# Kernel tuning notes

Hardware: AMD Instinct MI355X
Metric: run time of the kernel (lower is better)

## Reference

```python
"""Hybrid chunk-causal streaming-encoder trunk: DEPTH layers of
  x += W_out( sum_i sigmoid(gate_i(h)) * W_br_i(mixer_i(h)) ),  h = RMSNorm(x)
  x += SwiGLU(RMSNorm(x))
followed by a final RMSNorm. Three parallel token mixers share one combined input projection:
  A: differential attention (chunk-causal block mask + shared T5 relative bias)
  B: chunked band attention over own + 8 previous chunks with clipped relative bias
  C: forgetting attention (per-frame causal, cumulative log-forget bias)
Input  x: (BATCH, SEQ, D_MODEL) float32
Output  : (BATCH, SEQ, D_MODEL)
"""
import math
import jax, jax.numpy as jnp
from jax import lax

D_MODEL = 1024
BATCH = 2
SEQ = 16384
DEPTH = 2

CHUNK = 64
Q_BLOCK = 128
HEAD_DIM = 64
A_HEADS = 4
A_VDIM = 2 * HEAD_DIM
B_HEADS = 8
B_LEFT_CHUNKS = 8
B_BAND = (B_LEFT_CHUNKS + 1) * CHUNK
B_REL_CLIP = 128
C_HEADS = 8
T5_BUCKETS = 32
T5_MAX_DIST = 2048

N_BRANCH = 3
A_QK_W = A_HEADS * 2 * HEAD_DIM
A_V_W = A_HEADS * A_VDIM
B_W = B_HEADS * HEAD_DIM
C_W = C_HEADS * HEAD_DIM
IN_WIDTH = 2 * A_QK_W + A_V_W + 3 * B_W + 3 * C_W + C_HEADS + N_BRANCH * D_MODEL
D_FF = -(-8 * D_MODEL // (3 * 256)) * 256
RMS_EPS = 1e-6
NEG_INF = -1e30


def _split_points():
    widths = [A_QK_W, A_QK_W, A_V_W, B_W, B_W, B_W, C_W, C_W, C_W, C_HEADS, N_BRANCH * D_MODEL]
    pts, acc = [], 0
    for w in widths[:-1]:
        acc += w
        pts.append(acc)
    return pts


def _rmsnorm(x, g):
    xf = x.astype(jnp.float32)
    y = xf * lax.rsqrt(jnp.mean(xf * xf, axis=-1, keepdims=True) + RMS_EPS)
    return (y * g.astype(jnp.float32)).astype(x.dtype)


def _t5_bucket(rel):
    nb = T5_BUCKETS // 2
    max_exact = nb // 2
    n = jnp.abs(rel)
    nf = jnp.maximum(n, 1).astype(jnp.float32)
    large = max_exact + (jnp.log(nf / max_exact) / math.log(T5_MAX_DIST / max_exact) * (nb - max_exact)).astype(jnp.int32)
    large = jnp.minimum(large, nb - 1)
    return jnp.where(rel > 0, nb, 0) + jnp.where(n < max_exact, n, large)


def _diff_attention(q, k, v, t5_table, lam, lam_init, subln_g):
    b_, s_, h_ = q.shape[0], q.shape[1], q.shape[2]
    n_blk = s_ // Q_BLOCK
    scale = HEAD_DIM ** -0.5
    k_pos = jnp.arange(s_)
    k_chunk = k_pos // CHUNK
    qb = q.reshape(b_, n_blk, Q_BLOCK, h_, 2, HEAD_DIM).swapaxes(0, 1)

    def step(args):
        q_blk, i = args
        q_pos = i * Q_BLOCK + jnp.arange(Q_BLOCK)
        allowed = k_chunk[None, :] <= (q_pos // CHUNK)[:, None]
        bias = jnp.moveaxis(t5_table[_t5_bucket(k_pos[None, :] - q_pos[:, None])], -1, 0)
        s = jnp.einsum("bqhmd,bkhmd->bhmqk", q_blk, k).astype(jnp.float32) * scale
        s = jnp.where(allowed, s + bias.astype(jnp.float32)[None, :, None], NEG_INF)
        p = jax.nn.softmax(s, axis=-1)
        a = p[:, :, 0] - lam * p[:, :, 1]
        return jnp.einsum("bhqk,bkhe->bqhe", a.astype(v.dtype), v)

    o = lax.map(step, (qb, jnp.arange(n_blk)))
    o = o.swapaxes(0, 1).reshape(b_, s_, h_, A_VDIM)
    o = _rmsnorm(o, subln_g) * (1.0 - lam_init)
    return o.reshape(b_, s_, h_ * A_VDIM)


def _chunk_band_attention(q, k, v, rel_table):
    b_, s_, h_, d_ = q.shape
    n_chunk = s_ // CHUNK
    pad = B_LEFT_CHUNKS * CHUNK
    scale = d_ ** -0.5
    kp = jnp.pad(k, ((0, 0), (pad, 0), (0, 0), (0, 0)))
    vp = jnp.pad(v, ((0, 0), (pad, 0), (0, 0), (0, 0)))
    qi = jnp.arange(CHUNK)
    kj = jnp.arange(B_BAND)
    rel = jnp.clip((kj[None, :] - pad) - qi[:, None], -B_REL_CLIP, CHUNK - 1) + B_REL_CLIP
    bias = jnp.moveaxis(rel_table[rel], -1, 0).astype(jnp.float32)
    qc = q.reshape(b_, n_chunk, CHUNK, h_, d_).swapaxes(0, 1)

    def step(args):
        q_c, c = args
        start = c * CHUNK
        k_band = lax.dynamic_slice_in_dim(kp, start, B_BAND, axis=1)
        v_band = lax.dynamic_slice_in_dim(vp, start, B_BAND, axis=1)
        valid = (start - pad + kj) >= 0
        s = jnp.einsum("bqhd,bkhd->bhqk", q_c, k_band).astype(jnp.float32) * scale
        s = jnp.where(valid, s + bias, NEG_INF)
        p = jax.nn.softmax(s, axis=-1)
        return jnp.einsum("bhqk,bkhd->bqhd", p.astype(v.dtype), v_band)

    o = lax.map(step, (qc, jnp.arange(n_chunk)))
    return o.swapaxes(0, 1).reshape(b_, s_, h_ * d_)


def _forgetting_attention(q, k, v, log_f):
    b_, s_, h_, d_ = q.shape
    n_blk = s_ // Q_BLOCK
    scale = d_ ** -0.5
    c = jnp.cumsum(log_f, axis=1)
    c_k = c.transpose(0, 2, 1)
    k_pos = jnp.arange(s_)
    qb = q.reshape(b_, n_blk, Q_BLOCK, h_, d_).swapaxes(0, 1)
    cb = c.reshape(b_, n_blk, Q_BLOCK, h_).swapaxes(0, 1)

    def step(args):
        q_blk, c_blk, i = args
        q_pos = i * Q_BLOCK + jnp.arange(Q_BLOCK)
        causal = k_pos[None, :] <= q_pos[:, None]
        s = jnp.einsum("bqhd,bkhd->bhqk", q_blk, k).astype(jnp.float32) * scale
        s = s + c_blk.transpose(0, 2, 1)[..., None] - c_k[:, :, None, :]
        s = jnp.where(causal, s, NEG_INF)
        p = jax.nn.softmax(s, axis=-1)
        return jnp.einsum("bhqk,bkhd->bqhd", p.astype(v.dtype), v)

    o = lax.map(step, (qb, cb, jnp.arange(n_blk)))
    return o.swapaxes(0, 1).reshape(b_, s_, h_ * d_)


def setup_inputs(seed: int = 0) -> dict:
    key = jax.random.key(seed)
    ks = jax.random.split(key, 20)
    f32 = jnp.float32
    nrm = lambda k, shape, s: jax.random.normal(k, shape, f32) * s
    return {
        "x": nrm(ks[0], (BATCH, SEQ, D_MODEL), 1.0),
        "norm_mix_g": 1.0 + nrm(ks[1], (DEPTH, D_MODEL), 0.05),
        "w_in": nrm(ks[2], (DEPTH, D_MODEL, IN_WIDTH), D_MODEL ** -0.5),
        "b_forget": jax.random.uniform(ks[3], (DEPTH, C_HEADS), f32, 2.0, 6.0),
        "diff_lambda": nrm(ks[4], (DEPTH, 4, HEAD_DIM), 0.1),
        "diff_subln_g": 1.0 + nrm(ks[5], (DEPTH, A_VDIM), 0.05),
        "t5_table": nrm(ks[6], (T5_BUCKETS, A_HEADS), 0.5),
        "b_rel_table": nrm(ks[7], (DEPTH, B_REL_CLIP + CHUNK, B_HEADS), 0.5),
        "w_br_a": nrm(ks[8], (DEPTH, A_V_W, D_MODEL), A_V_W ** -0.5),
        "w_br_b": nrm(ks[9], (DEPTH, B_W, D_MODEL), B_W ** -0.5),
        "w_br_c": nrm(ks[10], (DEPTH, C_W, D_MODEL), C_W ** -0.5),
        "w_out": nrm(ks[11], (DEPTH, D_MODEL, D_MODEL), D_MODEL ** -0.5),
        "norm_ffn_g": 1.0 + nrm(ks[12], (DEPTH, D_MODEL), 0.05),
        "w_gate_up": nrm(ks[13], (DEPTH, D_MODEL, 2 * D_FF), D_MODEL ** -0.5),
        "w_down": nrm(ks[14], (DEPTH, D_FF, D_MODEL), D_FF ** -0.5),
        "final_norm_g": 1.0 + nrm(ks[15], (D_MODEL,), 0.05),
    }


def reference(x, norm_mix_g, w_in, b_forget, diff_lambda, diff_subln_g, t5_table, b_rel_table,
              w_br_a, w_br_b, w_br_c, w_out, norm_ffn_g, w_gate_up, w_down, final_norm_g):
    b_, s_, _ = x.shape
    splits = _split_points()
    for l in range(DEPTH):
        h = _rmsnorm(x, norm_mix_g[l])
        proj = h @ w_in[l]
        a_q, a_k, a_v, b_q, b_k, b_v, c_q, c_k, c_v, c_f, gates = jnp.split(proj, splits, axis=-1)

        lam_init = 0.8 - 0.6 * math.exp(-0.3 * l)
        lp = diff_lambda[l].astype(jnp.float32)
        lam = jnp.exp(jnp.sum(lp[0] * lp[1])) - jnp.exp(jnp.sum(lp[2] * lp[3])) + lam_init
        o_a = _diff_attention(a_q.reshape(b_, s_, A_HEADS, 2, HEAD_DIM),
                              a_k.reshape(b_, s_, A_HEADS, 2, HEAD_DIM),
                              a_v.reshape(b_, s_, A_HEADS, A_VDIM),
                              t5_table, lam, lam_init, diff_subln_g[l])

        o_b = _chunk_band_attention(b_q.reshape(b_, s_, B_HEADS, HEAD_DIM),
                                    b_k.reshape(b_, s_, B_HEADS, HEAD_DIM),
                                    b_v.reshape(b_, s_, B_HEADS, HEAD_DIM),
                                    b_rel_table[l])

        log_f = jax.nn.log_sigmoid((c_f + b_forget[l]).astype(jnp.float32))
        o_c = _forgetting_attention(c_q.reshape(b_, s_, C_HEADS, HEAD_DIM),
                                    c_k.reshape(b_, s_, C_HEADS, HEAD_DIM),
                                    c_v.reshape(b_, s_, C_HEADS, HEAD_DIM),
                                    log_f)

        g = jax.nn.sigmoid(gates.astype(jnp.float32)).astype(x.dtype).reshape(b_, s_, N_BRANCH, D_MODEL)
        merged = (g[:, :, 0] * (o_a @ w_br_a[l])
                  + g[:, :, 1] * (o_b @ w_br_b[l])
                  + g[:, :, 2] * (o_c @ w_br_c[l]))
        x = x + merged @ w_out[l]

        h = _rmsnorm(x, norm_ffn_g[l])
        gt, up = jnp.split(h @ w_gate_up[l], 2, axis=-1)
        x = x + (jax.nn.silu(gt) * up) @ w_down[l]
    return _rmsnorm(x, final_norm_g)
```

## Files before the change

kernel.hip:

```cpp
#include <hip/hip_runtime.h>
#include <hip/hip_cooperative_groups.h>
#include <hip/hip_bf16.h>
#include <cstdio>
#include <cstdint>
#include <cmath>
namespace cg = cooperative_groups;

#ifndef PH_MASK
#define PH_MASK 0x1ff
#endif
#ifndef MK_ONE_LAUNCH
#define MK_ONE_LAUNCH 1
#endif

#define LAS __attribute__((address_space(3)))
#define DI __device__ __forceinline__
typedef unsigned short bf16_t;
typedef short bf16x8 __attribute__((ext_vector_type(8)));
typedef short s16x4 __attribute__((ext_vector_type(4)));
typedef float f32x4 __attribute__((ext_vector_type(4)));
typedef float f32x16 __attribute__((ext_vector_type(16)));
typedef unsigned u32x4 __attribute__((ext_vector_type(4)));
typedef unsigned u32x2 __attribute__((ext_vector_type(2)));
typedef float f32x2_t __attribute__((ext_vector_type(2)));
// ... 308 lines not shown
                    *(u32x4*)(XB + o2) = w;
                    ss += ((x0[0] * x0[0] + x0[1] * x0[1]) + (x0[2] * x0[2] + x0[3] * x0[3])) + ((x1[0] * x1[0] + x1[1] * x1[1]) + (x1[2] * x1[2] + x1[3] * x1[3])); }
                ss += __shfl_xor(ss, 16); ss += __shfl_xor(ss, 32);
                if (fq == 0) atomicAdd(rssn + row, (unsigned)(fminf(ss, 4.0e6f) * 256.0f + 0.5f)); } }
    }
};
struct EpiSwiglu {
    static constexpr bool PERM = true, FUSE = false;
    bf16_t* H; const float* rss;
    __device__ __forceinline__ void operator()(AccRef acc, const Unit& u, int wr, int wc, int fr, int fq) const {
        const int row0 = u.pm * BM + wr * 64 + fr, col0 = u.pn * 128 + wc * 32 + 8 * fq;
#pragma unroll
        for (int ai = 0; ai < 2; ++ai)
#pragma unroll
            for (int m = 0; m < 4; ++m) { const int row = row0 + ai * HALF + m * 16; const float rs = rstd_of(rss, row);
                float hv[8];
#pragma unroll
                for (int n = 0; n < 2; ++n)
#pragma unroll
                    for (int j = 0; j < 4; ++j) { const float gt = acc[ai][0][m][n][j] * rs, up = acc[ai][1][m][n][j] * rs; hv[n * 4 + j] = gt * sigmoidf_(gt) * up; }
                u32x4 w; w.x = cvt_pk_bf16(hv[0], hv[1]); w.y = cvt_pk_bf16(hv[2], hv[3]); w.z = cvt_pk_bf16(hv[4], hv[5]); w.w = cvt_pk_bf16(hv[6], hv[7]);
                *(u32x4*)(H + (size_t)row * DFF + col0) = w; }
    }
};
}

namespace att {
constexpr int SLOT = 33792;
constexpr int NSLOT = 4, OFF_TAB = NSLOT * SLOT, TAB_BYTES = 8704, OFF_UNIT = OFF_TAB + TAB_BYTES, OFF_VOTE = OFF_UNIT + 64, LDS_BYTES = OFF_VOTE + 128;
typedef LAS const char* lds_cptr;
typedef short v4i16_t __attribute__((ext_vector_type(4)));

DI void glds16(const void* gsrc, unsigned lds_dst) { unsigned keep;
    asm volatile("s_mov_b32 %0, m0\n\ts_mov_b32 m0, %2\n\ts_nop 0\n\tglobal_load_lds_dwordx4 %1, off\n\ts_mov_b32 m0, %0" : "=&s"(keep) : "v"(gsrc), "s"(lds_dst) : "memory"); }
DI unsigned cvtpk(float lo, float hi) { f32x2_t v = {lo, hi}; bf16x2_t b = __builtin_convertvector(v, bf16x2_t); return __builtin_bit_cast(unsigned, b); }
DI s16x4 vtr(lds_cptr p) { return __builtin_bit_cast(s16x4, __builtin_amdgcn_ds_read_tr16_b64_v4i16((LAS v4i16_t*)p)); }
DI float max3f(float a, float b, float c) { float r; asm("v_max3_f32 %0, %1, %2, %3" : "=v"(r) : "v"(a), "v"(b), "v"(c)); return r; }
DI float swapmax(float m) { auto rr = __builtin_amdgcn_permlane32_swap(__float_as_uint(m), __float_as_uint(m), false, false); return fmaxf(__uint_as_float(rr[0]), __uint_as_float(rr[1])); }
DI float swapsum(float m) { auto rr = __builtin_amdgcn_permlane32_swap(__float_as_uint(m), __float_as_uint(m), false, false); return __uint_as_float(rr[0]) + __uint_as_float(rr[1]); }
DI void store_pair16(bf16_t* p_even, int hi, u32x2 a, u32x2 b, bool dry) {
    auto rx = __builtin_amdgcn_permlane32_swap(a.x, b.x, false, false); auto ry = __builtin_amdgcn_permlane32_swap(a.y, b.y, false, false);
    const u32x4 w = (u32x4){(unsigned)rx[0], (unsigned)ry[0], (unsigned)rx[1], (unsigned)ry[1]};
    if (!dry) *(u32x4*)(p_even + 8 * hi) = w;
}
#define ATT_WAIT_BAR() asm volatile("s_waitcnt vmcnt(0) lgkmcnt(0)\n\ts_barrier" ::: "memory")
#define ATT_WAIT_BAR_N(N) asm volatile("s_waitcnt vmcnt(" #N ") lgkmcnt(0)\n\ts_barrier" ::: "memory")

struct Params {
    bf16_t* Qp; const bf16_t* Kp; const bf16_t* Vp; const float* CK; const bf16_t* KX;
    const float* t5; const float* relb; const float* dlam; const float* subg; float lam_init;
    unsigned* counter; const unsigned* order; const unsigned* nrm;
};

template <int KIND> DI void attn_unit(const Params& P, int b, int h, int qb, char* shm, float lam, bool dry = false) {
    constexpr int NDB = (KIND == 0) ? 4 : 2;
    const int tid = opaque_tid(), lane = tid & 63, r32 = lane & 31, hi = lane >> 5; const int wid = __builtin_amdgcn_readfirstlane(tid >> 6);
    const long rowbase = (long)b * SEQ;
    int qrow0, qoff, T_lo, T_hi, wt_lo, wt_hi; const int m = wid >> 2;
    if (KIND == 0) { qrow0 = qb * 128 + 32 * (wid & 3); qoff = h * 128 + m * 64; T_lo = 0; T_hi = 2 * qb + 1; wt_lo = 0; wt_hi = 2 * qb + ((wid & 3) >> 1); }
    else if (KIND == 1) { qrow0 = qb * 256 + 32 * wid; qoff = 512 + h * 64; const int cq = 4 * qb + (wid >> 1); T_lo = 4 * qb - 8 < 0 ? 0 : 4 * qb - 8; T_hi = 4 * qb + 3; wt_lo = cq - 8 < 0 ? 0 : cq - 8; wt_hi = cq; }
    else { qrow0 = qb * 256 + 32 * wid; qoff = 1024 + h * 64; T_lo = 0; T_hi = 4 * qb + 3; wt_lo = 0; wt_hi = 4 * qb + (wid >> 1); }
    const int kvoff = (KIND == 0) ? h * 128 : qoff;
    const unsigned lds0 = (unsigned)(uintptr_t)shm;
    const lds_cptr shm3 = (lds_cptr)shm;
    const int hk = kvoff >> 6, vb0 = kvoff >> 5;
    const bf16_t* ksrc = P.Kp + ((size_t)(b * 24 + hk) * 256) * 4096 + wid * 512 + lane * 8;
    const bf16_t* vsrc0 = P.Vp + ((size_t)(b * 48 + vb0 + (wid >> 2)) * 256) * 2048 + (wid & 3) * 512 + lane * 8;
    const bf16_t* kxsrc = P.KX + ((size_t)(b * 8 + h) * SEQ + lane) * 8;
#define ATT_DMA(t, so) do { const unsigned sb_ = lds0 + (so); \
        glds16(ksrc + (size_t)(t) * 4096, (unsigned)__builtin_amdgcn_readfirstlane(sb_ + wid * 1024)); \
        if (KIND == 0) glds16(ksrc + (size_t)(t) * 4096 + (size_t)256 * 4096, (unsigned)__builtin_amdgcn_readfirstlane(sb_ + 8192 + wid * 1024)); \
        glds16(vsrc0 + (size_t)(t) * 2048, (unsigned)__builtin_amdgcn_readfirstlane(sb_ + 16384 + wid * 1024)); \
        if (KIND == 0) glds16(vsrc0 + (size_t)(t) * 2048 + (size_t)2 * 256 * 2048, (unsigned)__builtin_amdgcn_readfirstlane(sb_ + 16384 + 8192 + wid * 1024)); \
        if (KIND == 2 && wid == 0) glds16(kxsrc + (size_t)(t) * 64 * 8, (unsigned)__builtin_amdgcn_readfirstlane(sb_ + 32768)); } while (0)
    float cb = 0.f;
    if (KIND == 0) { cb = P.t5[15 * 4 + h] * LOG2E;
        for (int i = tid; i < 2175; i += 512) { const int rel = i - 2111; const int n = rel < 0 ? -rel : rel;
            int lg = 36 - __builtin_clz((unsigned)(n | 1)); lg = lg > 15 ? 15 : lg; int idx = n < 8 ? n : lg; idx += rel > 0 ? 16 : 0;
            *(LAS float*)(shm3 + OFF_TAB + i * 4) = P.t5[idx * 4 + h] * LOG2E - cb; } }
    if (KIND == 1) { cb = P.relb[h] * LOG2E;
        if (tid < 255) { int idx = tid - 191; idx = idx < -128 ? -128 : idx; *(LAS float*)(shm3 + OFF_TAB + tid * 4) = P.relb[(idx + 128) * 8 + h] * LOG2E - cb; } }
    const int NT = T_hi - T_lo + 1;
#define ATT_TILE(i) ((KIND == 2) ? T_hi - (i) : T_lo + (i))
    ATT_DMA(ATT_TILE(0), 0);
    if (NT > 1) ATT_DMA(ATT_TILE(1), SLOT);
    if (NT > 2) ATT_DMA(ATT_TILE(2), 2 * SLOT);
    bf16x8 qr[4];
    { const bf16_t* qp = P.Qp + (rowbase + qrow0 + r32) * PITCH + qoff + hi * 8;
#pragma unroll
      for (int d0 = 0; d0 < 4; ++d0) qr[d0] = *(const bf16x8*)(qp + d0 * 16); }
    float qkmax = 0.f;
    if (KIND == 2) { cb = P.CK[(size_t)(b * 8 + h) * SEQ + qrow0 + r32]; const unsigned* np = P.nrm + (b * 8 + h) * 4; qkmax = (sqrtf(__uint_as_float(np[0]) * __uint_as_float(np[2])) + sqrtf(__uint_as_float(np[1]) * __uint_as_float(np[3]))) * 1.001f + 0.01f; }
    asm volatile("" : "+v"(qr[0]), "+v"(qr[1]), "+v"(qr[2]), "+v"(qr[3]), "+v"(cb), "+v"(qkmax));
    bf16x8 ones = (bf16x8){0, 0, 0, 0, 0, 0, 0, 0}; if (KIND == 2 && hi == 0) { ones[0] = 0x3F80; ones[1] = 0x3F80; ones[2] = 0x3F80; }
    float mhat = 0.f, lsum = 0.f; f32x16 o[NDB]; f32x16 negm;
#pragma unroll
    for (int i = 0; i < NDB; ++i) o[i] = f32x16{};
#pragma unroll
    for (int r = 0; r < 16; ++r) negm[r] = cb;
    const int vlane = ((lane >> 4) & 1) * 32 + (lane & 3) * 8 + (4 * hi + ((lane & 15) >> 2)) * 64;
    LAS unsigned* vote = (LAS unsigned*)(shm3 + OFF_VOTE);
    if (KIND == 2 && tid < 32) vote[tid] = 0u;
    ATT_WAIT_BAR();
    int sc = 0, sd = 3 * SLOT;
    int nt_eff = NT;
#define SBAR() __builtin_amdgcn_sched_barrier(0)
#define PIN(x) asm volatile("" : "+v"(x))
#define MF(a_, b_, c_) __builtin_amdgcn_mfma_f32_32x32x16_bf16(a_, b_, c_, 0, 0, 0)
#define EX(v) __builtin_amdgcn_exp2f(v)
#define ATT_KLD(so_, h_) do { const lds_cptr kb_ = shm3 + (so_) + ((KIND == 0) ? m * 8192 : 0) + hi * 1024 + r32 * 16 + (h_) * 4096; \
        kf[0] = *(const LAS bf16x8*)(kb_); kf[1] = *(const LAS bf16x8*)(kb_ + 512); kf[2] = *(const LAS bf16x8*)(kb_ + 2048); kf[3] = *(const LAS bf16x8*)(kb_ + 2560); } while (0)
#define ATT_XLD(so_) do { if (KIND == 2) { const lds_cptr xb_ = shm3 + (so_) + 32768 + r32 * 16; x0 = *(const LAS bf16x8*)(xb_); x1 = *(const LAS bf16x8*)(xb_ + 512); if (hi) { x0 = (bf16x8){0, 0, 0, 0, 0, 0, 0, 0}; x1 = x0; } } } while (0)
#define ATT_FIX(P0, P1, t_) do { const int tt_ = (t_); \
        if (KIND == 0 && (tt_ * 64 + 63 - qrow0) > -2048) { const lds_cptr tp = shm3 + OFF_TAB + (tt_ * 64 - qrow0 - r32 + 4 * hi + 2111) * 4; \
            _Pragma("unroll") for (int r = 0; r < 16; ++r) { P0[r] += *(LAS const float*)(tp + 4 * ((r & 3) + 8 * (r >> 2))); P1[r] += *(LAS const float*)(tp + 4 * ((r & 3) + 8 * (r >> 2) + 32)); } } \
        if (KIND == 1 && tt_ >= (qrow0 >> 6) - 2) { const lds_cptr tp = shm3 + OFF_TAB + (tt_ * 64 - qrow0 - r32 + 4 * hi + 191) * 4; \
            _Pragma("unroll") for (int r = 0; r < 16; ++r) { P0[r] += *(LAS const float*)(tp + 4 * ((r & 3) + 8 * (r >> 2))); P1[r] += *(LAS const float*)(tp + 4 * ((r & 3) + 8 * (r >> 2) + 32)); } } \
        if (KIND == 2 && tt_ == wt_hi) { const int ql = (qrow0 & 63) + r32; \
            _Pragma("unroll") for (int r = 0; r < 16; ++r) { const int kv = (r & 3) + 8 * (r >> 2) + 4 * hi; if (kv > ql) P0[r] = -INFINITY; if (kv + 32 > ql) P1[r] = -INFINITY; } } \
        if (tt_ < wt_lo || tt_ > wt_hi) { _Pragma("unroll") for (int r = 0; r < 16; ++r) { P0[r] = -INFINITY; P1[r] = -INFINITY; } } } while (0)
#define ATT_DECIDE(P0, P1, rm_) do { if (__any((rm_) > 6.0f)) { const float dl = fmaxf((rm_), 0.f); mhat += dl; const float f = EX(-dl); lsum *= f; \
            _Pragma("unroll") for (int r = 0; r < 16; ++r) { P0[r] -= dl; P1[r] -= dl; negm[r] -= dl; } \
            _Pragma("unroll") for (int i2 = 0; i2 < NDB; ++i2) _Pragma("unroll") for (int r = 0; r < 16; ++r) o[i2][r] *= f; } } while (0)
#define ATT_STEP_BAR(i) do { if ((i) >= 1 && (i) + 2 < NT) { if (KIND == 0) ATT_WAIT_BAR_N(4); else if (KIND == 2 && wid == 0) ATT_WAIT_BAR_N(3); else ATT_WAIT_BAR_N(2); } else ATT_WAIT_BAR(); \
        if ((i) + 3 < NT) ATT_DMA(ATT_TILE((i) + 3), sd); \
        if (KIND == 2 && (i) >= 1) { const u32x4 v0 = *(const LAS u32x4*)(vote + 8 * (((i) - 1) & 3)), v1 = *(const LAS u32x4*)(vote + 8 * (((i) - 1) & 3) + 4); \
            if ((v0.x & v0.y & v0.z & v0.w & v1.x & v1.y & v1.z & v1.w) != 0u && (i) + 1 < nt_eff) nt_eff = (i) + 1; } } while (0)
    f32x16 pa0, pa1, pb0, pb1;
    bf16x8 kf[4], x0, x1;
    ATT_KLD(0, 0); ATT_XLD(0);
    pa0 = MF(kf[0], qr[0], negm); pa1 = MF(kf[1], qr[0], negm); pa0 = MF(kf[2], qr[1], pa0); pa1 = MF(kf[3], qr[1], pa1);
    SBAR(); ATT_KLD(0, 1); SBAR();
    pa0 = MF(kf[0], qr[2], pa0); pa1 = MF(kf[1], qr[2], pa1); pa0 = MF(kf[2], qr[3], pa0); pa1 = MF(kf[3], qr[3], pa1);
    if (KIND == 2) { pa0 = MF(x0, ones, pa0); pa1 = MF(x1, ones, pa1); }
// ... 87 lines not shown
#undef PIN
#undef MF
#undef EX
    const float rl = __builtin_amdgcn_rcpf(swapsum(lsum));
    bf16_t* orow = P.Qp + (rowbase + qrow0 + r32) * PITCH + ((KIND == 0) ? h * 128 : qoff);
    ATT_WAIT_BAR();
    if (KIND == 0) {
        LAS float* comb = (LAS float*)shm3 + (size_t)(wid & 3) * 4096 + lane;
        if (m == 1) {
#pragma unroll
            for (int db = 0; db < NDB; ++db)
#pragma unroll
                for (int r = 0; r < 16; ++r) comb[(db * 16 + r) * 64] = o[db][r] * rl;
        }
        ATT_WAIT_BAR();
        if (m == 0) {
            float ss = 0.f;
#pragma unroll
            for (int db = 0; db < NDB; ++db)
#pragma unroll
                for (int r = 0; r < 16; ++r) { const float d = o[db][r] * rl - lam * comb[(db * 16 + r) * 64]; o[db][r] = d; ss += d * d; }
            ss = swapsum(ss);
            const float sc = __builtin_amdgcn_rsqf(ss * (1.0f / 128.0f) + RMS_EPS) * (1.0f - P.lam_init);
#pragma unroll
            for (int db = 0; db < NDB; ++db)
#pragma unroll
                for (int g = 0; g < 4; g += 2) { u32x2 wp[2];
#pragma unroll
                    for (int e = 0; e < 2; ++e) { const f32x4 sg = *(const f32x4*)(P.subg + db * 32 + 8 * (g + e) + 4 * hi); const int r = 4 * (g + e);
                        wp[e].x = cvtpk(o[db][r] * sc * sg[0], o[db][r + 1] * sc * sg[1]); wp[e].y = cvtpk(o[db][r + 2] * sc * sg[2], o[db][r + 3] * sc * sg[3]); }
                    store_pair16(orow + db * 32 + 8 * g, hi, wp[0], wp[1], dry); }
        }
        ATT_WAIT_BAR();
    } else {
#pragma unroll
        for (int db = 0; db < NDB; ++db)
#pragma unroll
            for (int g = 0; g < 4; g += 2) { u32x2 wp[2];
#pragma unroll
                for (int e = 0; e < 2; ++e) { const int r = 4 * (g + e); wp[e].x = cvtpk(o[db][r] * rl, o[db][r + 1] * rl); wp[e].y = cvtpk(o[db][r + 2] * rl, o[db][r + 3] * rl); }
                store_pair16(orow + db * 32 + 8 * g, hi, wp[0], wp[1], dry); }
    }
#undef ATT_DMA
}

DI void attn_phase(const Params& P, char* shm) {
    const int tid = opaque_tid(), lane = tid & 63;
    float lam;
    { const float a = P.dlam[lane] * P.dlam[64 + lane], c = P.dlam[128 + lane] * P.dlam[192 + lane]; float sa = a, sc = c;
#pragma unroll
      for (int o = 1; o < 64; o <<= 1) { sa += __shfl_xor(sa, o); sc += __shfl_xor(sc, o); }
      lam = __builtin_amdgcn_exp2f(sa * LOG2E) - __builtin_amdgcn_exp2f(sc * LOG2E) + P.lam_init; }
    LAS unsigned* su = (LAS unsigned*)((att::lds_cptr)shm + OFF_UNIT);
    if (tid >= 256) __builtin_amdgcn_s_setprio(1);
    const unsigned xcd = (unsigned)__builtin_amdgcn_s_getreg((3 << 11) | 20) & 7u;
    for (unsigned k = 0; k < 8; ++k) {
        const unsigned q = (xcd + k) & 7u; unsigned* cnt = P.counter + 16 * q;
        for (;;) {
            if (tid == 0) su[0] = atomicAdd(cnt, 1u);
            ATT_WAIT_BAR();
            const unsigned ui = su[0];
            ATT_WAIT_BAR();
            if (ui >= 384u) break;
            const unsigned e = P.order[q * 384 + ui]; const int kind = e >> 28, b = (e >> 24) & 15, h = (e >> 16) & 255, qb = e & 0xffff;
#if defined(PROBE_REP_A) || defined(PROBE_REP_C)
            { const int reps = (kind == 0) ? PROBE_REP_A : (kind == 2 ? PROBE_REP_C : 1);
              for (int rep = 1; rep < reps; ++rep) { if (kind == 0) attn_unit<0>(P, b, h, qb, shm, lam, P.lam_init > -1.0f); else attn_unit<2>(P, b, h, qb, shm, lam, P.lam_init > -1.0f); ATT_WAIT_BAR(); } }
#endif
            if (kind == 0) attn_unit<0>(P, b, h, qb, shm, lam);
            else if (kind == 1) attn_unit<1>(P, b, h, qb, shm, lam);
            else attn_unit<2>(P, b, h, qb, shm, lam);
            ATT_WAIT_BAR();
        }
    }
    __builtin_amdgcn_s_setprio(0);
}
}

#define XB_TMO      128
#define XB_XCNT(j)  (256  + 64 * (j))
#define XB_XSUB(j)  (1280 + 64 * (j))
#define XB_XGEN(j)  (2304 + 64 * (j))
#define XB_TOP      3328
#define XB_TOPGEN   3392
#define XCD_BAR_WORDS 3456
#define XB_SPIN_CAP (1u << 18)

__device__ __forceinline__ unsigned xb_ld(unsigned* p)              { return __hip_atomic_load(p, __ATOMIC_RELAXED, __HIP_MEMORY_SCOPE_AGENT); }
__device__ __forceinline__ unsigned xb_add(unsigned* p, unsigned v) { return __hip_atomic_fetch_add(p, v, __ATOMIC_RELAXED, __HIP_MEMORY_SCOPE_AGENT); }
__device__ __forceinline__ unsigned xb_xcc_id() { return (unsigned)__builtin_amdgcn_s_getreg((3 << 11) | 20) & 0xFu; }
#define XB_SPIN(cond, bar) do { unsigned _sp = 0; while (cond) { __builtin_amdgcn_s_sleep(1); \
    if ((++_sp & 255u) == 0u) { if (xb_ld(&(bar)[XB_TMO])) break; if (_sp > XB_SPIN_CAP) { atomicAdd(&(bar)[XB_TMO], 1u); break; } } } } while (0)

struct XcdBarrier {
    unsigned* bar; unsigned x;
    volatile LAS unsigned* st;
};

__device__ __forceinline__ XcdBarrier xcd_barrier_post(unsigned* bar, volatile LAS unsigned* st) {
    XcdBarrier b; b.bar = bar; b.x = xb_xcc_id(); b.st = st;
    if (threadIdx.x == 0) (void)xb_add(&bar[XB_XCNT(b.x)], 1u);
    return b;
}
__device__ __forceinline__ void xcd_barrier_complete(unsigned* bar, unsigned x, unsigned& nloc, unsigned& nx) {
    const unsigned G = gridDim.x * gridDim.y * gridDim.z;
    unsigned sum, cnt, mine, sp = 0u;
    for (;;) {
        sum = 0u; cnt = 0u; mine = 0u;
#pragma unroll
        for (unsigned j = 0; j < 16; ++j) { const unsigned c = xb_ld(&bar[XB_XCNT(j)]); sum += c; cnt += (c > 0u) ? 1u : 0u; mine = (j == x) ? c : mine; }
        if (sum == G) break;
        __builtin_amdgcn_s_sleep(1);
        if ((++sp & 255u) == 0u) { if (xb_ld(&bar[XB_TMO])) break; if (sp > XB_SPIN_CAP) { atomicAdd(&bar[XB_TMO], 1u); break; } }
    }
    nloc = mine > 0u ? mine : 1u; nx = cnt > 0u ? cnt : 1u;
}

__device__ __forceinline__ void xcd_barrier(const XcdBarrier& b) {
    asm volatile("s_waitcnt vmcnt(0)" ::: "memory");
    __syncthreads();
    if (threadIdx.x == 0) {
        unsigned* bar = b.bar;
        __builtin_amdgcn_s_waitcnt(0);
        unsigned nloc = b.st[0], nx = b.st[1];
// ... 34 lines not shown
}
DI unsigned f2bf(float f) { unsigned u = __builtin_bit_cast(unsigned, f); return (u + 0x7fffu + ((u >> 16) & 1u)) >> 16; }
DI unsigned pk2(float lo, float hi) { return f2bf(lo) | (f2bf(hi) << 16); }

DI void conv_item(const float* W, int ldw, int src_col0, int k0, const float* gv, bf16_t* WT, int ldt, int dst_row0, LAS float* scr, int lane) {
    { f32x4 wv[8]; float gs[8];
#pragma unroll
      for (int i = 0; i < 8; ++i) { const int kk = 8 * i + (lane >> 3); wv[i] = *(const f32x4*)(W + (size_t)(k0 + kk) * ldw + src_col0 + (lane & 7) * 4); gs[i] = gv ? gv[k0 + kk] : 1.0f; }
#pragma unroll
      for (int i = 0; i < 8; ++i) { const int kk = 8 * i + (lane >> 3); LAS float* d = scr + kk * 33 + (lane & 7) * 4; const f32x4 v = wv[i] * gs[i]; d[0] = v.x; d[1] = v.y; d[2] = v.z; d[3] = v.w; } }
    asm volatile("s_waitcnt lgkmcnt(0)" ::: "memory");
    const int c = lane & 7;
#pragma unroll
    for (int j = 0; j < 4; ++j) { const int n = (lane >> 3) + 8 * j; const LAS float* s = scr + (8 * c) * 33 + n;
        u32x4 o; o.x = pk2(s[0 * 33], s[1 * 33]); o.y = pk2(s[2 * 33], s[3 * 33]); o.z = pk2(s[4 * 33], s[5 * 33]); o.w = pk2(s[6 * 33], s[7 * 33]);
        *(u32x4*)(WT + (size_t)(dst_row0 + n) * ldt + k0 + 8 * c) = o; }
    asm volatile("s_waitcnt lgkmcnt(0)" ::: "memory");
}

DI void conv_weights(const Args& a, LAS unsigned char* lds, int l, int gw, int NGW, int wave, int lane) {
    unsigned char* ws = a.ws;
    LAS float* scr = (LAS float*)(lds + wave * 16384);
    constexpr int I_QKV = 9 * 256, I_CF = 256, I_G = 16 * 96, I_BR = 3 * 256, I_OUT = 512, I_GU = 16 * 176, I_DN = 44 * 32;
    constexpr int I_LAYER = I_QKV + I_CF + I_G + I_BR + I_OUT + I_GU + I_DN;
    for (int it = gw; it < I_LAYER; it += NGW) {
        int r = it;
        unsigned char* wl = ws + WS_W + (size_t)l * W_LAYER;
        const float* w_in = a.in[2] + (size_t)l * D * INW; const float* gmix = a.in[1] + l * D;
        if (r < I_QKV) { const int grp = r / 256, q = r % 256, kb = q / 16, nb = q % 16;
            const int srcs[9] = {0, 1536, 3072, 512, 2048, 3584, 1024, 2560, 4096};
            int sc = 0;
#pragma unroll
            for (int i = 0; i < 9; ++i) sc = (grp == i) ? srcs[i] : sc;
            conv_item(w_in, INW, sc + nb * 32, kb * 64, gmix, (bf16_t*)(wl + W_QKV), D, grp * 512 + nb * 32, scr, lane); continue; } r -= I_QKV;
        if (r < I_CF) { bf16_t* dst = (bf16_t*)(wl + W_QKV) + (size_t)(4608 + r) * D;
            for (int k = lane; k < D; k += 64) dst[k] = (r < 8) ? (bf16_t)f2bf(w_in[(size_t)k * INW + 4608 + r] * gmix[k]) : (bf16_t)0; continue; } r -= I_CF;
        if (r < I_G) { const int kb = r / 96, nb = r % 96; conv_item(w_in, INW, 4616 + nb * 32, kb * 64, gmix, (bf16_t*)(wl + W_G), D, nb * 32, scr, lane); continue; } r -= I_G;
        if (r < I_BR) { const int br = r / 256, q = r % 256, kb = q / 32, nb = q % 32; const float* w = a.in[8 + br] + (size_t)l * 512 * D;
            conv_item(w, D, nb * 32, kb * 64, nullptr, (bf16_t*)(wl + W_BR), 512, br * 1024 + nb * 32, scr, lane); continue; } r -= I_BR;
        if (r < I_OUT) { const int kb = r / 32, nb = r % 32; conv_item(a.in[11] + (size_t)l * D * D, D, nb * 32, kb * 64, nullptr, (bf16_t*)(wl + W_OUT), D, nb * 32, scr, lane); continue; } r -= I_OUT;
        if (r < I_GU) { const int kb = r / 176, nb = r % 176; const int n0 = nb * 32, pn = n0 >> 8, bj = (n0 >> 7) & 1, j = n0 & 127;
            conv_item(a.in[13] + (size_t)l * D * 2 * DFF, 2 * DFF, bj * DFF + 128 * pn + j, kb * 64, a.in[12] + l * D, (bf16_t*)(wl + W_GU), D, n0, scr, lane); continue; } r -= I_GU;
        { const int kb = r / 32, nb = r % 32; conv_item(a.in[14] + (size_t)l * DFF * D, D, nb * 32, kb * 64, nullptr, (bf16_t*)(wl + W_DN), DFF, nb * 32, scr, lane); }
    }
}

DI void prologue(const Args& a, LAS unsigned char* lds, int gw, int NGW, int wave, int lane) {
    unsigned char* ws = a.ws;
    if (blockIdx.x == 0 && wave == 0 && lane < 16) {
        const int l = lane >> 3, q = lane & 7; unsigned* tab = (unsigned*)(ws + WS_ORDER) + (l * 8 + q) * 384; int ia = 0, ic0 = 0, ic1 = 0, pos = 0;
        int nh[2];
#pragma unroll
        for (int j = 0; j < 2; ++j) { const float bfv = a.in[3][l * 8 + ((2 * q + j) & 7)]; const float rate = 64.0f * __builtin_amdgcn_logf(1.0f + __builtin_amdgcn_exp2f((0.5f - bfv) * LOG2E)); float n = 82.0f / rate + 6.0f; n = n > 300.f ? 300.f : n; nh[j] = (int)n; }
        while (ia < 128 || ic0 < 64 || ic1 < 64) {
            const int t0 = 4 * (64 - ic0), t1 = 4 * (64 - ic1);
            const int ca = ia < 128 ? 48 * (128 - ia) : -1, c0 = ic0 < 64 ? 18 * (t0 < nh[0] ? t0 : nh[0]) : -1, c1 = ic1 < 64 ? 18 * (t1 < nh[1] ? t1 : nh[1]) : -1;
            if (ca >= c0 && ca >= c1) { const int qa = 127 - ia; tab[pos++] = (0u << 28) | ((unsigned)(q >> 2) << 24) | ((unsigned)(q & 3) << 16) | (unsigned)qa; ++ia; }
            else if (c0 >= c1) { const int qc = 63 - ic0, bh = 2 * q; tab[pos++] = (2u << 28) | ((unsigned)(bh >> 3) << 24) | ((unsigned)(bh & 7) << 16) | (unsigned)qc; ++ic0; }
            else { const int qc = 63 - ic1, bh = 2 * q + 1; tab[pos++] = (2u << 28) | ((unsigned)(bh >> 3) << 24) | ((unsigned)(bh & 7) << 16) | (unsigned)qc; ++ic1; }
        }
        for (int i = 0; i < 128; ++i) { const int qb = i / 2, bh = 2 * q + (i & 1); tab[256 + i] = (1u << 28) | ((unsigned)(bh >> 3) << 24) | ((unsigned)(bh & 7) << 16) | (unsigned)qb; }
    }
    conv_weights(a, lds, 0, gw, NGW, wave, lane);
    const float* x = a.in[0]; bf16_t* XB = (bf16_t*)(ws + WS_XB); float* rss0 = (float*)(ws + WS_CTL) + CW_RSS;
    for (int mrow = gw; mrow < M; mrow += 2 * NGW) {
        const int mrow2 = mrow + NGW; const bool has2 = mrow2 < M;
        const f32x4* xr = (const f32x4*)(x + (size_t)mrow * D) + lane; const f32x4* xr2 = (const f32x4*)(x + (size_t)(has2 ? mrow2 : mrow) * D) + lane;
        f32x4 xv[4], xw[4];
#pragma unroll
        for (int j = 0; j < 4; ++j) { xv[j] = xr[64 * j]; xw[j] = xr2[64 * j]; }
        unsigned long long* o8 = (unsigned long long*)(XB + (size_t)mrow * D) + lane; unsigned long long* o82 = (unsigned long long*)(XB + (size_t)mrow2 * D) + lane; float s = 0.f, s2 = 0.f;
#pragma unroll
        for (int j = 0; j < 4; ++j) { const f32x4 v = xv[j]; s += (v.x * v.x + v.y * v.y) + (v.z * v.z + v.w * v.w);
            o8[64 * j] = (unsigned long long)pk2(v.x, v.y) | ((unsigned long long)pk2(v.z, v.w) << 32); }
        if (has2) {
#pragma unroll
            for (int j = 0; j < 4; ++j) { const f32x4 v = xw[j]; s2 += (v.x * v.x + v.y * v.y) + (v.z * v.z + v.w * v.w);
                o82[64 * j] = (unsigned long long)pk2(v.x, v.y) | ((unsigned long long)pk2(v.z, v.w) << 32); } }
        s = wave_sum(s); s2 = wave_sum(s2);
        if (lane == 0) { ((unsigned*)rss0)[mrow] = (unsigned)(fminf(s, 1.6e7f) * 256.0f + 0.5f); if (has2) ((unsigned*)rss0)[mrow2] = (unsigned)(fminf(s2, 1.6e7f) * 256.0f + 0.5f); }
    }
}

DI void scan_phase(const Args& a, LAS unsigned char* lds) {
    if (blockIdx.x >= 16) return;
    const int seq = blockIdx.x, b = seq >> 3, h = seq & 7, tid = opaque_tid(), lane = tid & 63, wave = tid >> 6;
    const float* LF = (const float*)(a.ws + WS_LF); float* CK = (float*)(a.ws + WS_CK) + (size_t)seq * SEQ; u32x4* KX = (u32x4*)(a.ws + WS_KX) + (size_t)seq * SEQ;
    LAS float* wt = (LAS float*)lds;
    float v[32]; float run = 0.f;
#pragma unroll
    for (int j = 0; j < 32; ++j) { run += LF[((size_t)b * SEQ + tid * 32 + j) * 8 + h]; v[j] = run; }
    float inc = run;
#pragma unroll
    for (int o = 1; o < 64; o <<= 1) { const float t = __shfl_up(inc, o); if (lane >= o) inc += t; }
    if (lane == 63) wt[wave] = inc;
    __syncthreads();
    float base = inc - run;
    for (int w = 0; w < wave; ++w) base += wt[w];
#pragma unroll
    for (int j = 0; j < 32; ++j) { const float c = v[j] + base; CK[tid * 32 + j] = c;
        const float x = -c; const unsigned h1 = f2bf(x); const float r1 = x - __uint_as_float(h1 << 16); const unsigned h2 = f2bf(r1); const float r2 = r1 - __uint_as_float(h2 << 16); const unsigned h3 = f2bf(r2);
        KX[tid * 32 + j] = (u32x4){h1 | (h2 << 16), h3, 0u, 0u}; }
    __syncthreads();
}

DI void final_phase(const Args& a, int gw, int NGW, int lane) {
    const float* rss = (const float*)(a.ws + WS_CTL) + CW_RSS + 4 * (size_t)M; const f32x4* gf = (const f32x4*)a.in[15] + lane; const bf16_t* XB = (const bf16_t*)(a.ws + WS_XB);
    f32x4 gv[4];
#pragma unroll
    for (int j = 0; j < 4; ++j) gv[j] = gf[64 * j];
    for (int mrow = gw; mrow < M; mrow += NGW) {
        const float rs = pg8::rstd_of(rss, mrow);
        f32x4* xr = (f32x4*)(a.out + (size_t)mrow * D) + lane; const u32x2* xb = (const u32x2*)(XB + (size_t)mrow * D) + lane;
        u32x2 wv[4];
#pragma unroll
        for (int j = 0; j < 4; ++j) wv[j] = xb[64 * j];
#pragma unroll
        for (int j = 0; j < 4; ++j) { const u32x2 w = wv[j]; f32x4 v = (f32x4){__uint_as_float(w.x << 16), __uint_as_float(w.x & 0xffff0000u), __uint_as_float(w.y << 16), __uint_as_float(w.y & 0xffff0000u)}; v = v * rs * gv[j]; xr[64 * j] = v; }
    }
}

__global__ void __launch_bounds__(NWAVES * 64, 2) fwd_kernel(Args a) {
    extern __shared__ __attribute__((aligned(16))) unsigned char lds_raw[];
    LAS unsigned char* lds = (LAS unsigned char*)lds_raw;
    volatile LAS unsigned* bst = (volatile LAS unsigned*)(lds + LDS_BYTES - 16);
    if (threadIdx.x < 4) bst[threadIdx.x] = 0u;
    __syncthreads();
    XcdBarrier xbar; xbar.bar = (unsigned*)(a.ws + WS_CTL) + CW_BAR; xbar.x = 0; xbar.st = bst;
    for (int ph = a.ph_lo; ph < a.ph_hi; ++ph) {
        int G = gridDim.x, bx = blockIdx.x; __attribute__((address_space(1))) unsigned char* wsg = (__attribute__((address_space(1))) unsigned char*)a.ws;
        asm volatile("" : "+s"(G), "+s"(bx), "+s"(wsg));
        unsigned char* ws = (unsigned char*)wsg;
        const int vcu = (G % 8 == 0) ? (bx % 8) * (G / 8) + bx / 8 : bx;
        const int NGW = G * NWAVES;
        const int tid = opaque_tid(), lane = tid & 63, wave = __builtin_amdgcn_readfirstlane(tid >> 6); const int gw = vcu * NWAVES + wave;
        float* rssb = (float*)(ws + WS_CTL) + CW_RSS;
        bf16_t* XB = (bf16_t*)(ws + WS_XB); bf16_t* Qp = (bf16_t*)(ws + WS_QP); bf16_t* Kp = (bf16_t*)(ws + WS_KP); bf16_t* Vp = (bf16_t*)(ws + WS_VP);
        bf16_t* Mg = (bf16_t*)(ws + WS_MG); bf16_t* Gt = (bf16_t*)(ws + WS_G); bf16_t* HID = (bf16_t*)(ws + WS_HID);
        if (ph == 0) {
            { unsigned* ctl = (unsigned*)(ws + WS_CTL); const int gt = gw * 64 + lane, GT = NGW * 64;
              for (int i = gt; i < 12288; i += GT) ctl[i] = 0u;
              for (int i = CW_RSS + M + gt; i < CW_RSS + 5 * M; i += GT) ctl[i] = 0u; }
            if (PH_MASK & 256) prologue(a, lds, gw, NGW, wave, lane); }
        else if (ph == N_PHASES - 1) final_phase(a, gw, NGW, lane);
        else {
            const int l = (ph - 1) / 8, k = (ph - 1) % 8;
            unsigned char* wl = ws + WS_W + (size_t)l * W_LAYER;
            const float* rs_in = rssb + (size_t)(2 * l) * M; float* rs_mid = rssb + (size_t)(2 * l + 1) * M; float* rs_out = rssb + (size_t)(2 * l + 2) * M;
            if (k == 0 && (PH_MASK & 1)) {
                pg8::Gemm g{XB, (const bf16_t*)(wl + W_QKV), M, NQKV, D, D, D}; pg8::StaticOrder S; S.init(M, NQKV, G, bx);
                pg8::EpiQKV E{Qp, rs_in, (float*)(ws + WS_LF), a.in[3] + l * 8, (unsigned*)(ws + WS_CTL) + CW_NRM + 64 * l};
                pg8::gemm_phase<pg8::EpiQKV, pg8::StaticOrder, true>(lds, g, S, E);
            } else if (k == 1 && (PH_MASK & 2)) {
                if (l == 0 && bx >= 16) { const int w2 = __builtin_amdgcn_readfirstlane(opaque_tid() >> 6); conv_weights(a, lds, 1, (bx - 16) * NWAVES + w2, (G - 16) * NWAVES, w2, opaque_tid() & 63); }
                scan_phase(a, lds);
            } else if (k == 2 && (PH_MASK & 4)) {
                att::Params P{Qp, Kp, Vp, (const float*)(ws + WS_CK), (const bf16_t*)(ws + WS_KX), a.in[6], a.in[7] + (size_t)l * 192 * 8, a.in[4] + l * 256, a.in[5] + l * 128,
                              0.8f - 0.6f * expf(-0.3f * (float)l), (unsigned*)(ws + WS_CTL) + CW_QUEUE + 128 * l, (const unsigned*)(ws + WS_ORDER) + l * 8 * 384, (const unsigned*)(ws + WS_CTL) + CW_NRM + 64 * l};
                att::attn_phase(P, (char*)lds_raw);
            } else if (k == 3 && (PH_MASK & 8)) {
                pg8::Gemm g{XB, (const bf16_t*)(wl + W_G), M, 3072, D, D, D}; pg8::StaticOrder S; S.init(M, 3072, G, bx);
                pg8::EpiGate E{Gt, rs_in};
                pg8::gemm_phase<pg8::EpiGate, pg8::StaticOrder, true>(lds, g, S, E);
            } else if (k == 4 && (PH_MASK & 16)) {
                pg8::Gemm g{Qp, (const bf16_t*)(wl + W_BR), M, 3072, 512, PITCH, 512}; pg8::BranchOrder S; S.init(M, G, bx);
                pg8::EpiBranch3 E{Gt, Mg};
                pg8::gemm_phase<pg8::EpiBranch3, pg8::BranchOrder, true>(lds, g, S, E);
            } else if (k == 5 && (PH_MASK & 32)) {
                pg8::Gemm g{Mg, (const bf16_t*)(wl + W_OUT), M, D, D, D, D}; pg8::StaticOrder S; S.init(M, D, G, bx);
                pg8::EpiResid E{l == 0 ? a.in[0] : (const float*)nullptr, XB, (unsigned*)rs_mid};
                pg8::gemm_phase<pg8::EpiResid, pg8::StaticOrder, true>(lds, g, S, E);
// ... 39 lines not shown
```

Before: 5.914 ms.

## Cache attention bias tables across units, interleave band units in schedule, nontemporal IO

Attention units now track which bias table (kind, head) is already resident in LDS and skip rebuilding the T5 or band relative-bias table when the next unit reuses it. The per-queue work schedule now interleaves band-attention (kind 1) units into the cost-ordered list instead of appending them at the end, and reweights the forgetting-attention cost estimate. The input x loads and final output stores use nontemporal hints to avoid polluting cache. The table reuse relies on LDS table region not being overwritten by other unit kinds between calls, and the schedule change may shift load balance.

```diff
diff --git a/kernel.hip b/kernel.hip
--- a/kernel.hip
+++ b/kernel.hip
@@ -384,7 +384,7 @@
     unsigned* counter; const unsigned* order; const unsigned* nrm;
 };
 
-template <int KIND> DI void attn_unit(const Params& P, int b, int h, int qb, char* shm, float lam, bool dry = false) {
+template <int KIND> DI void attn_unit(const Params& P, int b, int h, int qb, char* shm, float lam, int& tabtag, bool dry = false) {
     constexpr int NDB = (KIND == 0) ? 4 : 2;
     const int tid = opaque_tid(), lane = tid & 63, r32 = lane & 31, hi = lane >> 5; const int wid = __builtin_amdgcn_readfirstlane(tid >> 6);
     const long rowbase = (long)b * SEQ;
@@ -406,12 +406,14 @@
         if (KIND == 0) glds16(vsrc0 + (size_t)(t) * 2048 + (size_t)2 * 256 * 2048, (unsigned)__builtin_amdgcn_readfirstlane(sb_ + 16384 + 8192 + wid * 1024)); \
         if (KIND == 2 && wid == 0) glds16(kxsrc + (size_t)(t) * 64 * 8, (unsigned)__builtin_amdgcn_readfirstlane(sb_ + 32768)); } while (0)
     float cb = 0.f;
+    const int want = (KIND << 8) | h;
     if (KIND == 0) { cb = P.t5[15 * 4 + h] * LOG2E;
-        for (int i = tid; i < 2175; i += 512) { const int rel = i - 2111; const int n = rel < 0 ? -rel : rel;
+        if (tabtag != want) for (int i = tid; i < 2175; i += 512) { const int rel = i - 2111; const int n = rel < 0 ? -rel : rel;
             int lg = 36 - __builtin_clz((unsigned)(n | 1)); lg = lg > 15 ? 15 : lg; int idx = n < 8 ? n : lg; idx += rel > 0 ? 16 : 0;
             *(LAS float*)(shm3 + OFF_TAB + i * 4) = P.t5[idx * 4 + h] * LOG2E - cb; } }
     if (KIND == 1) { cb = P.relb[h] * LOG2E;
-        if (tid < 255) { int idx = tid - 191; idx = idx < -128 ? -128 : idx; *(LAS float*)(shm3 + OFF_TAB + tid * 4) = P.relb[(idx + 128) * 8 + h] * LOG2E - cb; } }
+        if (tabtag != want && tid < 255) { int idx = tid - 191; idx = idx < -128 ? -128 : idx; *(LAS float*)(shm3 + OFF_TAB + tid * 4) = P.relb[(idx + 128) * 8 + h] * LOG2E - cb; } }
+    if (KIND != 2) tabtag = want;
     const int NT = T_hi - T_lo + 1;
 #define ATT_TILE(i) ((KIND == 2) ? T_hi - (i) : T_lo + (i))
     ATT_DMA(ATT_TILE(0), 0);
@@ -605,6 +607,7 @@
       for (int o = 1; o < 64; o <<= 1) { sa += __shfl_xor(sa, o); sc += __shfl_xor(sc, o); }
       lam = __builtin_amdgcn_exp2f(sa * LOG2E) - __builtin_amdgcn_exp2f(sc * LOG2E) + P.lam_init; }
     LAS unsigned* su = (LAS unsigned*)((att::lds_cptr)shm + OFF_UNIT);
+    int tabtag = -1;
     if (tid >= 256) __builtin_amdgcn_s_setprio(1);
     const unsigned xcd = (unsigned)__builtin_amdgcn_s_getreg((3 << 11) | 20) & 7u;
     for (unsigned k = 0; k < 8; ++k) {
@@ -620,9 +623,9 @@
             { const int reps = (kind == 0) ? PROBE_REP_A : (kind == 2 ? PROBE_REP_C : 1);
               for (int rep = 1; rep < reps; ++rep) { if (kind == 0) attn_unit<0>(P, b, h, qb, shm, lam, P.lam_init > -1.0f); else attn_unit<2>(P, b, h, qb, shm, lam, P.lam_init > -1.0f); ATT_WAIT_BAR(); } }
 #endif
-            if (kind == 0) attn_unit<0>(P, b, h, qb, shm, lam);
-            else if (kind == 1) attn_unit<1>(P, b, h, qb, shm, lam);
-            else attn_unit<2>(P, b, h, qb, shm, lam);
+            if (kind == 0) attn_unit<0>(P, b, h, qb, shm, lam, tabtag);
+            else if (kind == 1) attn_unit<1>(P, b, h, qb, shm, lam, tabtag);
+            else attn_unit<2>(P, b, h, qb, shm, lam, tabtag);
             ATT_WAIT_BAR();
         }
     }
@@ -763,14 +766,15 @@
         int nh[2];
 #pragma unroll
         for (int j = 0; j < 2; ++j) { const float bfv = a.in[3][l * 8 + ((2 * q + j) & 7)]; const float rate = 64.0f * __builtin_amdgcn_logf(1.0f + __builtin_amdgcn_exp2f((0.5f - bfv) * LOG2E)); float n = 82.0f / rate + 6.0f; n = n > 300.f ? 300.f : n; nh[j] = (int)n; }
-        while (ia < 128 || ic0 < 64 || ic1 < 64) {
+        int ib = 0;
+        while (ia < 128 || ic0 < 64 || ic1 < 64 || ib < 128) {
             const int t0 = 4 * (64 - ic0), t1 = 4 * (64 - ic1);
-            const int ca = ia < 128 ? 48 * (128 - ia) : -1, c0 = ic0 < 64 ? 18 * (t0 < nh[0] ? t0 : nh[0]) : -1, c1 = ic1 < 64 ? 18 * (t1 < nh[1] ? t1 : nh[1]) : -1;
-            if (ca >= c0 && ca >= c1) { const int qa = 127 - ia; tab[pos++] = (0u << 28) | ((unsigned)(q >> 2) << 24) | ((unsigned)(q & 3) << 16) | (unsigned)qa; ++ia; }
-            else if (c0 >= c1) { const int qc = 63 - ic0, bh = 2 * q; tab[pos++] = (2u << 28) | ((unsigned)(bh >> 3) << 24) | ((unsigned)(bh & 7) << 16) | (unsigned)qc; ++ic0; }
-            else { const int qc = 63 - ic1, bh = 2 * q + 1; tab[pos++] = (2u << 28) | ((unsigned)(bh >> 3) << 24) | ((unsigned)(bh & 7) << 16) | (unsigned)qc; ++ic1; }
-        }
-        for (int i = 0; i < 128; ++i) { const int qb = i / 2, bh = 2 * q + (i & 1); tab[256 + i] = (1u << 28) | ((unsigned)(bh >> 3) << 24) | ((unsigned)(bh & 7) << 16) | (unsigned)qb; }
+            const int ca = ia < 128 ? 48 * (128 - ia) : -1, c0 = ic0 < 64 ? 24 * (t0 < nh[0] ? t0 : nh[0]) : -1, c1 = ic1 < 64 ? 24 * (t1 < nh[1] ? t1 : nh[1]) : -1, cbb = ib < 128 ? 200 : -1;
+            if (ca >= c0 && ca >= c1 && ca >= cbb) { const int qa = 127 - ia; tab[pos++] = (0u << 28) | ((unsigned)(q >> 2) << 24) | ((unsigned)(q & 3) << 16) | (unsigned)qa; ++ia; }
+            else if (c0 >= c1 && c0 >= cbb) { const int qc = 63 - ic0, bh = 2 * q; tab[pos++] = (2u << 28) | ((unsigned)(bh >> 3) << 24) | ((unsigned)(bh & 7) << 16) | (unsigned)qc; ++ic0; }
+            else if (c1 >= cbb) { const int qc = 63 - ic1, bh = 2 * q + 1; tab[pos++] = (2u << 28) | ((unsigned)(bh >> 3) << 24) | ((unsigned)(bh & 7) << 16) | (unsigned)qc; ++ic1; }
+            else { const int qb = ib / 2, bh = 2 * q + (ib & 1); tab[pos++] = (1u << 28) | ((unsigned)(bh >> 3) << 24) | ((unsigned)(bh & 7) << 16) | (unsigned)qb; ++ib; }
+        }
     }
     conv_weights(a, lds, 0, gw, NGW, wave, lane);
     const float* x = a.in[0]; bf16_t* XB = (bf16_t*)(ws + WS_XB); float* rss0 = (float*)(ws + WS_CTL) + CW_RSS;
@@ -779,7 +783,7 @@
         const f32x4* xr = (const f32x4*)(x + (size_t)mrow * D) + lane; const f32x4* xr2 = (const f32x4*)(x + (size_t)(has2 ? mrow2 : mrow) * D) + lane;
         f32x4 xv[4], xw[4];
 #pragma unroll
-        for (int j = 0; j < 4; ++j) { xv[j] = xr[64 * j]; xw[j] = xr2[64 * j]; }
+        for (int j = 0; j < 4; ++j) { xv[j] = __builtin_nontemporal_load(xr + 64 * j); xw[j] = __builtin_nontemporal_load(xr2 + 64 * j); }
         unsigned long long* o8 = (unsigned long long*)(XB + (size_t)mrow * D) + lane; unsigned long long* o82 = (unsigned long long*)(XB + (size_t)mrow2 * D) + lane; float s = 0.f, s2 = 0.f;
 #pragma unroll
         for (int j = 0; j < 4; ++j) { const f32x4 v = xv[j]; s += (v.x * v.x + v.y * v.y) + (v.z * v.z + v.w * v.w);
@@ -827,7 +831,7 @@
 #pragma unroll
         for (int j = 0; j < 4; ++j) wv[j] = xb[64 * j];
 #pragma unroll
-        for (int j = 0; j < 4; ++j) { const u32x2 w = wv[j]; f32x4 v = (f32x4){__uint_as_float(w.x << 16), __uint_as_float(w.x & 0xffff0000u), __uint_as_float(w.y << 16), __uint_as_float(w.y & 0xffff0000u)}; v = v * rs * gv[j]; xr[64 * j] = v; }
+        for (int j = 0; j < 4; ++j) { const u32x2 w = wv[j]; f32x4 v = (f32x4){__uint_as_float(w.x << 16), __uint_as_float(w.x & 0xffff0000u), __uint_as_float(w.y << 16), __uint_as_float(w.y & 0xffff0000u)}; v = v * rs * gv[j]; __builtin_nontemporal_store(v, xr + 64 * j); }
     }
 }
 
```

New measurement: 5.863 ms. About the same (-0.9%).
